# Performance work log

Hardware: AMD Instinct MI355X
Metric: run time of the kernel (lower is better)

The kernel has to match this reference:

```python
"""One inference step of a hybrid diffusion / flow-matching backbone (4 interleaved layers).

Layer pattern (layer i uses mixer i mod 3, every layer followed by a SwiGLU FFN):
  layer 0: A chunked gMLP spatial-gating mixer
  layer 1: B grouped-query attention (qk RMSNorm, 2-D axial rotary on latent tokens)
  layer 2: C multi-scale centred pooling mixer
  layer 3: A chunked gMLP spatial-gating mixer
Every sub-layer uses sandwich RMSNorm and adaLN shift/scale/gate from SiLU(cond) @ W_mod[l] + b_mod[l];
cond = c for latent tokens, the learned constant c_ctx for context tokens.

Group (i) context pass : x_prompt (BATCH, SEQ, D_MODEL) -> y_prompt (BATCH, SEQ, D_MODEL), context reads only context.
Group (ii) denoising    : x_sample (DEC_BATCH, DEC_SEQ, D_MODEL), c (DEC_BATCH, D_MODEL),
                          cache_k / cache_v (DEC_BATCH, N_B_LAYERS, PAST_LEN, N_KV_HEADS, HEAD_DIM)
                          -> y_sample (DEC_BATCH, DEC_SEQ, D_MODEL); latent queries attend in one softmax to
                          all latent keys (rotary) plus all cached context keys (no position).

Returns (y_prompt, y_sample, state_k, state_v) with
  state_k, state_v : (BATCH, N_B_LAYERS, SEQ, N_KV_HEADS, HEAD_DIM)  context keys (after qk-norm, no rotary) / values
                     of every attention layer, same layout as cache_k / cache_v.
"""
import jax, jax.numpy as jnp
from jax import lax

D_MODEL = 2048
BATCH = 32
SEQ = 256
DEPTH = 4
DEC_BATCH = 8
DEC_SEQ = 4096
PAST_LEN = 512

GRID_W = 64
N_MIXERS = 3
N_A_LAYERS = (DEPTH + 2) // 3
N_B_LAYERS = (DEPTH + 1) // 3
N_C_LAYERS = DEPTH // 3
CHUNK = 128
A_WIDTH = D_MODEL
A_GROUPS = 8
A_GROUP_DIM = A_WIDTH // A_GROUPS
HEAD_DIM = 128
N_Q_HEADS = D_MODEL // HEAD_DIM
N_KV_HEADS = 4
Q_PER_KV = N_Q_HEADS // N_KV_HEADS
Q_BLOCK = 128
ROPE_THETA = 10000.0
ROPE_AXIS_DIM = HEAD_DIM // 2
POOL_WINDOWS = (2, 4, 8, 16)
POOL_GROUP_DIM = D_MODEL // len(POOL_WINDOWS)
FFN_HIDDEN = -(-8 * D_MODEL // (3 * 256)) * 256
N_MOD = 6
EPS = 1e-6


def _rms(x, g):
    xf = x.astype(jnp.float32)
    y = xf * lax.rsqrt(jnp.mean(xf * xf, axis=-1, keepdims=True) + EPS)
    return (y * g.astype(jnp.float32)).astype(x.dtype)


def _swiglu(h, w_gu, w_down):
    gu = h @ w_gu
    g, u = gu[..., :FFN_HIDDEN], gu[..., FFN_HIDDEN:]
    return (jax.nn.silu(g) * u) @ w_down


def _chunk_gmlp(h, w_in, g_v, w_s, b_s, w_out):
    B, T, _ = h.shape
    a = h @ w_in
    u, v = a[..., :A_WIDTH], a[..., A_WIDTH:]
    v = _rms(v, g_v).reshape(B, T // CHUNK, CHUNK, A_GROUPS, A_GROUP_DIM)
    s = jnp.einsum('gpq,bnqge->bnpge', w_s, v) + b_s.T[None, None, :, :, None]
    return (u * s.reshape(B, T, A_WIDTH)) @ w_out


def _pool_mixer(h, w_pool, scale):
    B, T, D = h.shape
    hf = h.astype(jnp.float32)
    cs = jnp.concatenate([jnp.zeros((B, 1, D), jnp.float32), jnp.cumsum(hf, axis=1)], axis=1)
    t = jnp.arange(T)
    outs = []
    for j, w in enumerate(POOL_WINDOWS):
        lo = jnp.clip(t - w // 2, 0, T)
        hi = jnp.clip(t + w // 2, 0, T)
        sl = slice(j * POOL_GROUP_DIM, (j + 1) * POOL_GROUP_DIM)
        cnt = (hi - lo).astype(jnp.float32)[None, :, None]
        outs.append((cs[:, hi, sl] - cs[:, lo, sl]) / cnt - hf[:, :, sl])
    p = jnp.stack(outs, axis=2).astype(h.dtype)
    y = jnp.einsum('btgc,gcd->btgd', p, w_pool).reshape(B, T, D)
    return y * scale


def _rope_2d(x):
    T = x.shape[1]
    t = jnp.arange(T)
    n_rows = T // GRID_W
    row = jnp.minimum(t // GRID_W, n_rows - 1).astype(jnp.float32)
    col = (t % GRID_W).astype(jnp.float32)
    inv = jnp.power(ROPE_THETA, -jnp.arange(0, ROPE_AXIS_DIM, 2, dtype=jnp.float32) / ROPE_AXIS_DIM)
    ang = jnp.concatenate([row[:, None] * inv, col[:, None] * inv], axis=-1)
    ang = ang.reshape((1, T) + (1,) * (x.ndim - 3) + (HEAD_DIM // 2,))
    cos, sin = jnp.cos(ang), jnp.sin(ang)
    xr = x.astype(jnp.float32).reshape(x.shape[:-1] + (HEAD_DIM // 2, 2))
    x1, x2 = xr[..., 0], xr[..., 1]
    out = jnp.stack([x1 * cos - x2 * sin, x1 * sin + x2 * cos], axis=-1)
    return out.reshape(x.shape).astype(x.dtype)


def _qkv(h, w_qkv, q_norm, k_norm):
    B, T, _ = h.shape
    qkv = h @ w_qkv
    nq, nk = N_Q_HEADS * HEAD_DIM, N_KV_HEADS * HEAD_DIM
    q = qkv[..., :nq].reshape(B, T, N_KV_HEADS, Q_PER_KV, HEAD_DIM)
    k = qkv[..., nq:nq + nk].reshape(B, T, N_KV_HEADS, HEAD_DIM)
    v = qkv[..., nq + nk:].reshape(B, T, N_KV_HEADS, HEAD_DIM)
    return _rms(q, q_norm), _rms(k, k_norm), v


def _attend(q, k, v):
    B, T = q.shape[:2]
    nb = T // Q_BLOCK
    qb = q.reshape(B, nb, Q_BLOCK, N_KV_HEADS, Q_PER_KV, HEAD_DIM).swapaxes(0, 1)
    scale = HEAD_DIM ** -0.5

    def one(qi):
        s = jnp.einsum('bqhgd,bkhd->bhgqk', qi, k).astype(jnp.float32) * scale
        p = jax.nn.softmax(s, axis=-1).astype(v.dtype)
        return jnp.einsum('bhgqk,bkhd->bqhgd', p, v)

    o = lax.map(one, qb)
    return o.swapaxes(0, 1).reshape(B, T, N_Q_HEADS * HEAD_DIM)


def _trunk(x, cond, cache_k, cache_v, p):
    latent = cache_k is not None
    Bc = cond.shape[0]
    ia = ib = ic = 0
    new_k, new_v = [], []
    for l in range(DEPTH):
        mod = (jax.nn.silu(cond) @ p['w_mod'][l] + p['b_mod'][l]).reshape(Bc, 1, N_MOD, D_MODEL)
        h = _rms(x, p['norm_mix_pre'][l]) * (1 + mod[:, :, 1]) + mod[:, :, 0]
        kind = l % N_MIXERS
        if kind == 0:
            m = _chunk_gmlp(h, p['a_w_in'][ia], p['a_norm_v'][ia], p['a_w_s'][ia], p['a_b_s'][ia], p['a_w_out'][ia])
            ia += 1
        elif kind == 1:
            q, k, v = _qkv(h, p['b_w_qkv'][ib], p['b_q_norm'][ib], p['b_k_norm'][ib])
            if latent:
                q, k = _rope_2d(q), _rope_2d(k)
                k_all = jnp.concatenate([k, cache_k[:, ib].astype(k.dtype)], axis=1)
                v_all = jnp.concatenate([v, cache_v[:, ib].astype(v.dtype)], axis=1)
                o = _attend(q, k_all, v_all)
            else:
                new_k.append(k)
                new_v.append(v)
                o = _attend(q, k, v)
            m = o @ p['b_w_o'][ib]
            ib += 1
        else:
            m = _pool_mixer(h, p['c_w_pool'][ic], p['c_scale'][ic])
            ic += 1
        x = x + mod[:, :, 2] * _rms(m, p['norm_mix_post'][l])
        h = _rms(x, p['norm_ffn_pre'][l]) * (1 + mod[:, :, 4]) + mod[:, :, 3]
        f = _swiglu(h, p['f_w_gu'][l], p['f_w_down'][l])
        x = x + mod[:, :, 5] * _rms(f, p['norm_ffn_post'][l])
    if latent:
        return x, None, None
    return x, jnp.stack(new_k, axis=1), jnp.stack(new_v, axis=1)


def setup_inputs(seed: int = 0) -> dict:
    key = jax.random.key(seed)
    ks = jax.random.split(key, 26)
    n = lambda k, shape, s: jax.random.normal(k, shape, jnp.float32) * s
    D = D_MODEL
    qkv_out = (N_Q_HEADS + 2 * N_KV_HEADS) * HEAD_DIM
    kv_shape = (DEC_BATCH, N_B_LAYERS, PAST_LEN, N_KV_HEADS, HEAD_DIM)
    return {
        'x_prompt': n(ks[0], (BATCH, SEQ, D), 1.0),
        'x_sample': n(ks[1], (DEC_BATCH, DEC_SEQ, D), 1.0),
        'cache_k': n(ks[2], kv_shape, 1.0),
        'cache_v': n(ks[3], kv_shape, 1.0),
        'c': n(ks[4], (DEC_BATCH, D), 1.0),
        'c_ctx': n(ks[5], (D,), 1.0),
        'w_mod': n(ks[6], (DEPTH, D, N_MOD * D), D ** -0.5),
        'b_mod': n(ks[7], (DEPTH, N_MOD * D), 0.01),
        'norm_mix_pre': 1.0 + n(ks[8], (DEPTH, D), 0.02),
        'norm_mix_post': 1.0 + n(ks[9], (DEPTH, D), 0.02),
        'norm_ffn_pre': 1.0 + n(ks[10], (DEPTH, D), 0.02),
        'norm_ffn_post': 1.0 + n(ks[11], (DEPTH, D), 0.02),
        'a_w_in': n(ks[12], (N_A_LAYERS, D, 2 * A_WIDTH), D ** -0.5),
        'a_norm_v': 1.0 + n(ks[13], (N_A_LAYERS, A_WIDTH), 0.02),
        'a_w_s': n(ks[14], (N_A_LAYERS, A_GROUPS, CHUNK, CHUNK), CHUNK ** -0.5),
        'a_b_s': 1.0 + n(ks[15], (N_A_LAYERS, A_GROUPS, CHUNK), 0.02),
        'a_w_out': n(ks[16], (N_A_LAYERS, A_WIDTH, D), A_WIDTH ** -0.5),
        'b_w_qkv': n(ks[17], (N_B_LAYERS, D, qkv_out), D ** -0.5),
        'b_q_norm': 1.0 + n(ks[18], (N_B_LAYERS, HEAD_DIM), 0.02),
        'b_k_norm': 1.0 + n(ks[19], (N_B_LAYERS, HEAD_DIM), 0.02),
        'b_w_o': n(ks[20], (N_B_LAYERS, N_Q_HEADS * HEAD_DIM, D), (N_Q_HEADS * HEAD_DIM) ** -0.5),
        'c_w_pool': n(ks[21], (N_C_LAYERS, len(POOL_WINDOWS), POOL_GROUP_DIM, POOL_GROUP_DIM), POOL_GROUP_DIM ** -0.5),
        'c_scale': 1.0 + n(ks[22], (N_C_LAYERS, D), 0.1),
        'f_w_gu': n(ks[23], (DEPTH, D, 2 * FFN_HIDDEN), D ** -0.5),
        'f_w_down': n(ks[24], (DEPTH, FFN_HIDDEN, D), FFN_HIDDEN ** -0.5),
    }


def reference(x_prompt, x_sample, cache_k, cache_v, c, c_ctx, w_mod, b_mod,
              norm_mix_pre, norm_mix_post, norm_ffn_pre, norm_ffn_post,
              a_w_in, a_norm_v, a_w_s, a_b_s, a_w_out,
              b_w_qkv, b_q_norm, b_k_norm, b_w_o,
              c_w_pool, c_scale, f_w_gu, f_w_down):
    p = {
        'w_mod': w_mod, 'b_mod': b_mod,
        'norm_mix_pre': norm_mix_pre, 'norm_mix_post': norm_mix_post,
        'norm_ffn_pre': norm_ffn_pre, 'norm_ffn_post': norm_ffn_post,
        'a_w_in': a_w_in, 'a_norm_v': a_norm_v, 'a_w_s': a_w_s, 'a_b_s': a_b_s, 'a_w_out': a_w_out,
        'b_w_qkv': b_w_qkv, 'b_q_norm': b_q_norm, 'b_k_norm': b_k_norm, 'b_w_o': b_w_o,
        'c_w_pool': c_w_pool, 'c_scale': c_scale, 'f_w_gu': f_w_gu, 'f_w_down': f_w_down,
    }
    y_prompt, state_k, state_v = _trunk(x_prompt, c_ctx[None, :], None, None, p)
    y_sample, _, _ = _trunk(x_sample, c, cache_k, cache_v, p)
    return (y_prompt, y_sample, state_k, state_v)
```

## Files before the change

### kernel.hip

```cpp
#include <hip/hip_runtime.h>
#include <cstdio>
#include <cstdint>

#ifndef MK_ONE_LAUNCH
#define MK_ONE_LAUNCH 1
#endif

#define GAS __attribute__((address_space(1)))
#define LAS __attribute__((address_space(3)))
typedef unsigned short bf16_t;
typedef short bf16x8 __attribute__((ext_vector_type(8)));
typedef short s16x4 __attribute__((ext_vector_type(4)));
typedef float f32x2 __attribute__((ext_vector_type(2)));
typedef float f32x4 __attribute__((ext_vector_type(4)));
typedef float f32x8 __attribute__((ext_vector_type(8)));
typedef float f32x16 __attribute__((ext_vector_type(16)));
typedef unsigned u32x2 __attribute__((ext_vector_type(2)));
typedef unsigned u32x4 __attribute__((ext_vector_type(4)));

constexpr int DM = 2048, FFH = 5632, NCTX = 8192, NLAT = 32768, MTOK = NCTX + NLAT;
constexpr int LAT_B = 8, LAT_T = 4096, PAST = 512, KV_T = LAT_T + PAST;
constexpr int KVROWS = NCTX + LAT_B * KV_T;
constexpr int NCOND = 9, NMOD = 6, MODW = NMOD * DM;
constexpr float EPS = 1e-6f;
// ... 443 lines not shown
            xb_add(&bar[XB_XGEN(b.x)], 1u);
            asm volatile("s_waitcnt vmcnt(0)" ::: "memory");
        } else {
            XB_SPIN(xb_ld(&bar[XB_XGEN(b.x)]) == gen, bar);
            __builtin_amdgcn_fence(__ATOMIC_ACQUIRE, "agent");
            asm volatile("s_waitcnt vmcnt(0)" ::: "memory");
        }
    }
    __syncthreads();
}

struct Args { const float* in[25]; float* out; unsigned char* ws; int ph_lo, ph_hi; };
enum { I_XP = 0, I_XS, I_CK, I_CV, I_C, I_CCTX, I_WMOD, I_BMOD, I_NMPRE, I_NMPOST, I_NFPRE, I_NFPOST, I_AWIN, I_ANV, I_AWS, I_ABS, I_AWOUT,
       I_BWQKV, I_BQN, I_BKN, I_BWO, I_CWP, I_CSC, I_FWGU, I_FWDN };
constexpr int NPHASE = 35;

__device__ __forceinline__ void tr_item(const float* W, int K, int N, bf16_t* WT, int mode, LAS float* scr, int item, int lane) {
    const int nblk = N / 32, kb = item / nblk, nb = item % nblk, k0 = 64 * kb, n0 = 32 * nb;
    int d0 = n0;
    if (mode == 1) d0 = n0 < FFH ? (n0 / 128) * 256 + (n0 % 128) : ((n0 - FFH) / 128) * 256 + 128 + ((n0 - FFH) % 128);
    float tv_[32];
#pragma unroll
    for (int i = 0; i < 32; ++i) { const int kk = 2 * i + (lane >> 5); tv_[i] = __builtin_nontemporal_load(W + (size_t)(k0 + kk) * N + n0 + (lane & 31)); }
#pragma unroll
    for (int i = 0; i < 32; ++i) { const int kk = 2 * i + (lane >> 5); scr[kk * 33 + (lane & 31)] = tv_[i]; }
    asm volatile("s_waitcnt lgkmcnt(0)" ::: "memory");
    const int c = lane & 7;
#pragma unroll
    for (int j = 0; j < 4; ++j) { const int n = (lane >> 3) + 8 * j; const LAS float* s = scr + (8 * c) * 33 + n;
        u32x4 o; o.x = cvt_pk_bf16(s[0 * 33], s[1 * 33]); o.y = cvt_pk_bf16(s[2 * 33], s[3 * 33]); o.z = cvt_pk_bf16(s[4 * 33], s[5 * 33]); o.w = cvt_pk_bf16(s[6 * 33], s[7 * 33]);
        __builtin_nontemporal_store(o, (u32x4*)(WT + (size_t)(d0 + n) * K + k0 + 8 * c)); }
    asm volatile("s_waitcnt lgkmcnt(0)" ::: "memory");
}
__device__ __forceinline__ void tr_matrix(const float* W, int K, int N, bf16_t* WT, int mode, LAS float* scr, int gw, int ngw, int lane) {
    const int nitems = (K / 64) * (N / 32);
    for (int it = gw; it < nitems; it += ngw) tr_item(W, K, N, WT, mode, scr, it, lane);
}

__global__ void __launch_bounds__(NTHR, 2) fwd(Args args) {
    extern __shared__ __attribute__((aligned(16))) unsigned char lds_raw[];
    LAS unsigned char* lds = (LAS unsigned char*)lds_raw;
    typedef const __attribute__((address_space(4))) unsigned char* kptr_t;
    const int G = gridDim.x, bid = blockIdx.x;
    const int vcu = __builtin_amdgcn_readfirstlane((G % 8 == 0) ? (bid % 8) * (G / 8) + bid / 8 : bid);
    const int lo = args.ph_lo, hi = args.ph_hi;
    {
        const int tid0 = threadIdx.x;
        for (int u = tid0; u < (LDS_BYTES - RING_BYTES) / 4; u += NTHR) ((LAS unsigned*)(lds + RING_BYTES))[u] = 0u;
        __syncthreads();
    }
    XcdBarrier bar; bar.bar = (unsigned*)(args.ws + WS_CTL) + CW_BAR; bar.x = 0; bar.st = (volatile LAS unsigned*)(lds + MISC_OFF + 32);
    if (hi - lo > 1) bar = xcd_barrier_post((unsigned*)(args.ws + WS_CTL) + CW_BAR, (volatile LAS unsigned*)(lds + MISC_OFF + 32));

#define KARG_IN(i) (*(const float* const __attribute__((address_space(4)))*)(kp + 8 * (i)))
#define PH_BEGIN(id) if (lo <= (id) && (id) < hi) { \
    kptr_t kp = (kptr_t)__builtin_amdgcn_kernarg_segment_ptr(); asm volatile("" : "+s"(kp)); \
    unsigned char* ws = *(unsigned char* const __attribute__((address_space(4)))*)(kp + 8 * 26); float* OUT = *(float* const __attribute__((address_space(4)))*)(kp + 8 * 25); \
    int tid = threadIdx.x; asm volatile("" : "+v"(tid)); const int lane = tid & 63, wave = __builtin_amdgcn_readfirstlane(tid >> 6); (void)lane; (void)wave; (void)OUT; (void)ws;
#define PH_END(id) if ((id) + 1 < hi) xcd_barrier(bar); }
#define MODP ((float*)(ws + WS_MODP))
#define MOD ((float*)(ws + WS_MOD))
#define ROPE ((f32x2*)(ws + WS_ROPE))
#define VSS ((float*)(ws + WS_VSS))
#define WGU ((bf16_t*)(ws + WS_WGU))
#define WDN ((bf16_t*)(ws + WS_WDN))
#define WIN ((bf16_t*)(ws + WS_WIN))
#define WOUT ((bf16_t*)(ws + WS_WOUT))
#define WQKV ((bf16_t*)(ws + WS_WQKV))
#define WO ((bf16_t*)(ws + WS_WO))
#define WPOOL ((bf16_t*)(ws + WS_WPOOL))
#define HB ((bf16_t*)(ws + WS_H))
#define MB ((bf16_t*)(ws + WS_MB))
#define BIG ((bf16_t*)(ws + WS_BIG))
#define UB BIG
#define VBUF ((bf16_t*)(ws + WS_BIG + BIG_V))
#define QB BIG
#define KRAW ((bf16_t*)(ws + WS_BIG + BIG_KR))
#define VRAW ((bf16_t*)(ws + WS_BIG + BIG_VR))
#define KB ((bf16_t*)(ws + WS_KB))
#define VB ((bf16_t*)(ws + WS_VB))
#define XB ((bf16_t*)(ws + WS_XB))

    PH_BEGIN(0)
    {
        const int gw = vcu * NWAVES + wave, ngw = G * NWAVES;
        LAS float* scr = (LAS float*)(lds + wave * 16384);
        for (int l = 0; l < 4; ++l) {
            tr_matrix(KARG_IN(I_FWGU) + (size_t)l * DM * 2 * FFH, DM, 2 * FFH, WGU + (size_t)l * 2 * FFH * DM, 1, scr, gw, ngw, lane);
            tr_matrix(KARG_IN(I_FWDN) + (size_t)l * FFH * DM, FFH, DM, WDN + (size_t)l * DM * FFH, 0, scr, gw, ngw, lane);
        }
        for (int l = 0; l < 2; ++l) {
            tr_matrix(KARG_IN(I_AWIN) + (size_t)l * DM * 2 * DM, DM, 2 * DM, WIN + (size_t)l * 2 * DM * DM, 0, scr, gw, ngw, lane);
            tr_matrix(KARG_IN(I_AWOUT) + (size_t)l * DM * DM, DM, DM, WOUT + (size_t)l * DM * DM, 0, scr, gw, ngw, lane);
        }
        tr_matrix(KARG_IN(I_BWQKV), DM, 3072, WQKV, 0, scr, gw, ngw, lane);
        tr_matrix(KARG_IN(I_BWO), DM, DM, WO, 0, scr, gw, ngw, lane);
        for (int gq = 0; gq < 4; ++gq) tr_matrix(KARG_IN(I_CWP) + (size_t)gq * 512 * 512, 512, 512, WPOOL + (size_t)gq * 512 * 512, 0, scr, gw, ngw, lane);
        __syncthreads();
        LAS float* sl = (LAS float*)lds;
        for (int i = tid; i < NCOND * DM; i += NTHR) { const int b = i / DM, k = i % DM; const float c = b == 0 ? KARG_IN(I_CCTX)[k] : KARG_IN(I_C)[(b - 1) * DM + k]; sl[i] = c / (1.0f + expf(-c)); }
        __syncthreads();
        for (int it = vcu; it < 4 * 24 * 8; it += G) {
            const int l = it / 192, cb = (it % 192) / 8, ks = it % 8, col = cb * 512 + tid;
            float acc[NCOND];
#pragma unroll
            for (int b = 0; b < NCOND; ++b) acc[b] = 0.f;
            const float* wp = KARG_IN(I_WMOD) + ((size_t)l * DM + ks * 256) * MODW + col;
#pragma unroll 8
            for (int k4 = 0; k4 < 64; ++k4) {
                const float w0 = __builtin_nontemporal_load(wp + (size_t)(4 * k4 + 0) * MODW), w1 = __builtin_nontemporal_load(wp + (size_t)(4 * k4 + 1) * MODW), w2 = __builtin_nontemporal_load(wp + (size_t)(4 * k4 + 2) * MODW), w3 = __builtin_nontemporal_load(wp + (size_t)(4 * k4 + 3) * MODW);
#pragma unroll
                for (int b = 0; b < NCOND; ++b) { const f32x4 s4 = *(const LAS f32x4*)(sl + b * DM + ks * 256 + 4 * k4); acc[b] += (s4[0] * w0 + s4[1] * w1) + (s4[2] * w2 + s4[3] * w3); }
            }
#pragma unroll
            for (int b = 0; b < NCOND; ++b) MODP[((size_t)(l * 8 + ks) * NCOND + b) * MODW + col] = acc[b];
        }
        for (size_t i = (size_t)bid * NTHR + tid; i < (size_t)2 * LAT_B * PAST * 64; i += (size_t)G * NTHR) {
            const int which = (int)(i / ((size_t)LAT_B * PAST * 64)); const size_t j = i % ((size_t)LAT_B * PAST * 64);
            const int b = (int)(j / (PAST * 64)), s = (int)((j / 64) % PAST), c8 = (int)(j % 64) * 8;
            const float* src = KARG_IN(which ? I_CV : I_CK) + ((size_t)(b * PAST + s) * 512 + c8);
            const f32x4 a = __builtin_nontemporal_load((const f32x4*)src), bb = __builtin_nontemporal_load((const f32x4*)(src + 4));
            u32x4 w; w.x = cvt_pk_bf16(a[0], a[1]); w.y = cvt_pk_bf16(a[2], a[3]); w.z = cvt_pk_bf16(bb[0], bb[1]); w.w = cvt_pk_bf16(bb[2], bb[3]);
            *(u32x4*)((which ? VB : KB) + ((size_t)(NCTX + b * KV_T + LAT_T + s) * 512 + c8)) = w;
        }
        if (bid == 0) for (int i = tid; i < 64 * 32; i += NTHR) { const int pos = i / 32, j = i % 32; const float inv = powf(10000.0f, -(float)(2 * j) / 64.0f); const float ang = (float)pos * inv;
            ROPE[i] = (f32x2){cosf(ang), sinf(ang)}; }
        __syncthreads();
    }
    PH_END(0)

    PH_BEGIN(1)
    for (int i = bid * NTHR + tid; i < 4 * NCOND * MODW; i += G * NTHR) {
        const int l = i / (NCOND * MODW), b = (i / MODW) % NCOND, j = i % MODW;
        float s = KARG_IN(I_BMOD)[l * MODW + j];
#pragma unroll
        for (int ks = 0; ks < 8; ++ks) s += MODP[((size_t)(l * 8 + ks) * NCOND + b) * MODW + j];
        MOD[i] = s;
    }
    PH_END(1)

    for (int l = 0; l <= 4; ++l) {
        const int kind = l % 3, ia = l / 3, pbase = 2 + 8 * l;
        for (int half = 0; half < 2; ++half) {
            if (half == 1 && l == 4) break;
            const int pid = half == 0 ? (l == 4 ? 34 : pbase) : pbase + 5;
            if (half == 1) {
                if (kind == 0) {
                    PH_BEGIN(pbase + 1)
                    { pg8::Gemm g{HB, WIN + (size_t)ia * 2 * DM * DM, DM, DM, DM, 31}; pg8::StaticOrder S; S.init(MTOK, 2 * DM, G, bid);
                      pg8::EpiUV E{UB, VBUF, VSS}; pg8::gemm_phase<pg8::EpiUV, pg8::StaticOrder>(lds, g, S, E, tid); }
                    PH_END(pbase + 1)
                    PH_BEGIN(pbase + 2)
                    {
                        constexpr int NUH = (MTOK / 128) * 16, S_OFF = 32768, S_STRIDE = 264;
                        const int H = wave >> 2, ht = tid & 255, pr = wave & 3, r32 = lane & 31, hh = lane >> 5;
                        LAS unsigned char* Lh = lds + H * 66560;
                        LAS float* rsb = (LAS float*)(lds + 133120 + H * 1024);
                        LAS float* bgl = (LAS float*)(lds + 135168 + H * 1024);
                        const float* Ws = KARG_IN(I_AWS) + (size_t)ia * 8 * 128 * 128; const float* Bs = KARG_IN(I_ABS) + (size_t)ia * 8 * 128; const float* Gv = KARG_IN(I_ANV) + (size_t)ia * DM;
                        const int ustart = vcu * 2 + H, ustride = 2 * G, nmax = (NUH + ustride - 1) / ustride;
                        const int sr = ht >> 4, sc = (ht & 15) * 8;
#define GATE_BAR() do { asm volatile("s_waitcnt lgkmcnt(0)" ::: "memory"); __builtin_amdgcn_s_barrier(); asm volatile("" ::: "memory"); } while (0)
#define GATE_RS(UU, BUF) do { if (ht < 128) { const f32x4* vp4 = (const f32x4*)(VSS + (size_t)(((UU) >> 4) * 128 + ht) * 32); float sq = 0.f; \
                                _Pragma("unroll") for (int i = 0; i < 8; ++i) { const f32x4 t4 = vp4[i]; sq += (t4[0] + t4[1]) + (t4[2] + t4[3]); } \
                                rsb[(BUF) * 128 + ht] = 1.0f / sqrtf(sq * (1.0f / DM) + EPS); } } while (0)
#define GATE_SC8(V, R) ({ const u32x4 w_ = __builtin_bit_cast(u32x4, (V)); u32x4 o_; o_.x = cvt_pk_bf16(bflo(w_.x) * (R), bfhi(w_.x) * (R)); o_.y = cvt_pk_bf16(bflo(w_.y) * (R), bfhi(w_.y) * (R)); \
                                o_.z = cvt_pk_bf16(bflo(w_.z) * (R), bfhi(w_.z) * (R)); o_.w = cvt_pk_bf16(bflo(w_.w) * (R), bfhi(w_.w) * (R)); __builtin_bit_cast(bf16x8, o_); })
                        int cur_key = -1; bool have_prev = false; size_t pgo = 0;
                        if (ustart < NUH) GATE_RS(ustart, 0);
                        __syncthreads();
                        if (H == 1) GATE_BAR();
                        for (int it = 0; it < nmax; ++it) {
                            const int u = ustart + it * ustride; const bool valid = u < NUH;
                            const int n = u >> 4, gq = (u >> 1) & 7, hf = u & 1, row0 = n * 128;
                            if (valid && (u & 15) != cur_key) {
                                cur_key = u & 15;
                                if (ht < 128) bgl[ht] = Bs[gq * 128 + ht]; else bgl[ht] = Gv[gq * 256 + hf * 128 + (ht - 128)];
                            }
                            { const int un = u + ustride; if (un < NUH) GATE_RS(un, (it + 1) & 1); }
                            if (have_prev) {
#pragma unroll
                                for (int i_ = 0; i_ < 8; ++i_) { const int ci = ht + i_ * 256, pp_ = ci >> 4, ch = ci & 15;
                                    const LAS u32x2* sp = (const LAS u32x2*)(Lh + S_OFF + pp_ * S_STRIDE + ch * 16); const u32x2 s0 = sp[0], s1 = sp[1];
                                    const size_t go = pgo + (size_t)pp_ * DM + ch * 8; const u32x4 uw = __builtin_nontemporal_load((const u32x4*)(UB + go)); u32x4 ow;
                                    ow.x = cvt_pk_bf16(bflo(uw.x) * bflo(s0.x), bfhi(uw.x) * bfhi(s0.x)); ow.y = cvt_pk_bf16(bflo(uw.y) * bflo(s0.y), bfhi(uw.y) * bfhi(s0.y));
                                    ow.z = cvt_pk_bf16(bflo(uw.z) * bflo(s1.x), bfhi(uw.z) * bfhi(s1.x)); ow.w = cvt_pk_bf16(bflo(uw.w) * bflo(s1.y), bfhi(uw.w) * bfhi(s1.y));
                                    *(u32x4*)(HB + go) = ow; }
                                have_prev = false;
                            }
                            if (valid) {
                                const LAS float* rsc = rsb + (it & 1) * 128;
                                const bf16_t* src = VBUF + (size_t)(row0 + sr) * DM + gq * 256 + hf * 128 + sc;
#pragma unroll
                                for (int kt = 0; kt < 2; ++kt)
#pragma unroll
                                    for (int j = 0; j < 4; ++j) { const int q = kt * 64 + sr + 16 * j;
                                        const bf16x8 v = __builtin_nontemporal_load((const bf16x8*)(src + (size_t)(kt * 64 + 16 * j) * DM));
                                        *(LAS bf16x8*)(Lh + kt * 16384 + att::v_st(sr + 16 * j, sc)) = GATE_SC8(v, rsc[q]); }
                            }
                            GATE_BAR();
                            if (valid) {
                                f32x16 o[4] = {};
#pragma unroll
                                for (int kt = 0; kt < 2; ++kt) {
                                    bf16x8 paW[4]; const float* wrow = Ws + ((size_t)gq * 128 + 32 * pr + r32) * 128 + kt * 64 + 8 * hh;
#pragma unroll
                                    for (int s2 = 0; s2 < 4; ++s2) { const f32x4 wa = *(const f32x4*)(wrow + 16 * s2), wb = *(const f32x4*)(wrow + 16 * s2 + 4);
                                        u32x4 w; w.x = cvt_pk_bf16(wa[0], wa[1]); w.y = cvt_pk_bf16(wa[2], wa[3]); w.z = cvt_pk_bf16(wb[0], wb[1]); w.w = cvt_pk_bf16(wb[2], wb[3]);
                                        paW[s2] = __builtin_bit_cast(bf16x8, w); }
                                    const int vb = (int)(unsigned)(uintptr_t)(Lh + kt * 16384) + att::v_rd_base(lane);
                                    att::pv_d0(o, vb, paW[0], paW[1], paW[2], paW[3]);
                                }
                                float gvr[4];
#pragma unroll
                                for (int d0 = 0; d0 < 4; ++d0) gvr[d0] = bgl[128 + d0 * 32 + r32];
#pragma unroll
                                for (int r = 0; r < 16; ++r) { const int pp = 32 * pr + att::crow(r, hh); const float bs = bgl[pp];
#pragma unroll
                                    for (int d0 = 0; d0 < 4; ++d0) *(LAS unsigned short*)(Lh + S_OFF + pp * S_STRIDE + (d0 * 32 + r32) * 2) = f2bf(o[d0][r] * gvr[d0] + bs); }
                                have_prev = true; pgo = (size_t)row0 * DM + gq * 256 + hf * 128;
                            }
                            GATE_BAR();
                        }
                        if (have_prev) {
#pragma unroll
                            for (int i_ = 0; i_ < 8; ++i_) { const int ci = ht + i_ * 256, pp_ = ci >> 4, ch = ci & 15;
                                const LAS u32x2* sp = (const LAS u32x2*)(Lh + S_OFF + pp_ * S_STRIDE + ch * 16); const u32x2 s0 = sp[0], s1 = sp[1];
                                const size_t go = pgo + (size_t)pp_ * DM + ch * 8; const u32x4 uw = __builtin_nontemporal_load((const u32x4*)(UB + go)); u32x4 ow;
                                ow.x = cvt_pk_bf16(bflo(uw.x) * bflo(s0.x), bfhi(uw.x) * bfhi(s0.x)); ow.y = cvt_pk_bf16(bflo(uw.y) * bflo(s0.y), bfhi(uw.y) * bfhi(s0.y));
                                ow.z = cvt_pk_bf16(bflo(uw.z) * bflo(s1.x), bfhi(uw.z) * bfhi(s1.x)); ow.w = cvt_pk_bf16(bflo(uw.w) * bflo(s1.y), bfhi(uw.w) * bfhi(s1.y));
                                *(u32x4*)(HB + go) = ow; }
                        }
                        if (H == 0) GATE_BAR();
                        __syncthreads();
#undef GATE_BAR
#undef GATE_RS
#undef GATE_SC8
                    }
                    PH_END(pbase + 2)
                } else if (kind == 1) {
                    PH_BEGIN(pbase + 1)
                    { pg8::Gemm g{HB, WQKV, DM, DM, DM, 31}; pg8::StaticOrder S; S.init(MTOK, 3072, G, bid);
                      pg8::EpiQKV E{QB, KRAW, VB, OUT + OUT_SV}; pg8::gemm_phase<pg8::EpiQKV, pg8::StaticOrder>(lds, g, S, E, tid); }
                    PH_END(pbase + 1)
                    PH_BEGIN(pbase + 2)
                    {
                        const float* kn = KARG_IN(I_BKN);
                        for (int u = vcu; u < MTOK / 32; u += G) {
                            for (int rr = 0; rr < 4; ++rr) {
                                const int r = u * 32 + wave * 4 + rr; const bool lat = r >= NCTX;
                                int kvrow = r, prow = 0, pcol = 0;
                                if (lat) { const int b = (r - NCTX) >> 12, t = (r - NCTX) & 4095; kvrow = NCTX + b * KV_T + t; prow = t >> 6; pcol = t & 63; }
                                {
                                    const u32x4 w = __builtin_nontemporal_load((const u32x4*)(KRAW + (size_t)r * 512 + lane * 8)); float x[8];
                                    x[0] = bflo(w.x); x[1] = bfhi(w.x); x[2] = bflo(w.y); x[3] = bfhi(w.y); x[4] = bflo(w.z); x[5] = bfhi(w.z); x[6] = bflo(w.w); x[7] = bfhi(w.w);
                                    float ss = 0.f;
#pragma unroll
                                    for (int i = 0; i < 8; ++i) ss += x[i] * x[i];
                                    ss = row16_sum(ss);
                                    const float rstd = 1.0f / sqrtf(ss * (1.0f / 128.0f) + EPS); const int l16 = lane & 15;
#pragma unroll
                                    for (int i = 0; i < 8; ++i) x[i] = x[i] * rstd * kn[l16 * 8 + i];
                                    if (lat) { const f32x2* cs = ROPE + (l16 < 8 ? prow : pcol) * 32 + ((l16 * 4) & 31);
#pragma unroll
                                        for (int ii = 0; ii < 4; ++ii) { const f32x2 c = cs[ii]; const float x1 = x[2 * ii], x2 = x[2 * ii + 1]; x[2 * ii] = x1 * c.x - x2 * c.y; x[2 * ii + 1] = x1 * c.y + x2 * c.x; } }
                                    u32x4 o; o.x = cvt_pk_bf16(x[0], x[1]); o.y = cvt_pk_bf16(x[2], x[3]); o.z = cvt_pk_bf16(x[4], x[5]); o.w = cvt_pk_bf16(x[6], x[7]);
                                    *(u32x4*)(KB + (size_t)kvrow * 512 + lane * 8) = o;
                                    if (!lat) { float* sk = OUT + OUT_SK + (size_t)r * 512 + lane * 8; *(f32x4*)sk = (f32x4){x[0], x[1], x[2], x[3]}; *(f32x4*)(sk + 4) = (f32x4){x[4], x[5], x[6], x[7]}; }
                                }
                            }
                        }
                    }
                    PH_END(pbase + 2)
                    PH_BEGIN(pbase + 3)
                    {
                        char* ldsg = (char*)lds_raw;
                        for (int s = vcu; s < 2048 + 512; s += G) {
                            int qrow, kvrow0, h, kvh, seq, t0q;
                            if (s < 2048) {
                                int pidx, uip;
                                if (G == 256) { const int i = s >> 8, v = s & 255, x = v >> 5, j = v & 31; pidx = x * 4 + (i >> 1); uip = (i & 1) * 32 + j; } else { pidx = s >> 6; uip = s & 63; }
                                const int b = pidx >> 2, qb = uip & 15; kvh = pidx & 3; h = kvh * 4 + (uip >> 4);
                                qrow = NCTX + b * LAT_T + qb * 256; kvrow0 = NCTX + b * KV_T; seq = KV_T; t0q = qb * 256;
                            } else {
                                const int id = s - 2048, b = id >> 4; h = id & 15; kvh = h >> 2; qrow = b * 256; kvrow0 = qrow; seq = 256; t0q = -1;
                            }
                            const size_t qoff = (size_t)__builtin_amdgcn_readfirstlane(qrow) * DM + (size_t)__builtin_amdgcn_readfirstlane(h * 128);
                            const size_t koff = (size_t)__builtin_amdgcn_readfirstlane(kvrow0) * 512 + (size_t)__builtin_amdgcn_readfirstlane(kvh * 128);
                            seq = __builtin_amdgcn_readfirstlane(seq);
                            const bf16_t* qp = QB + qoff; bf16_t* op = HB + qoff; const bf16_t* kkp = KB + koff; const bf16_t* vp = VB + koff;
                            att::attn_dense_body(qp, kkp, vp, op, seq, (LAS char*)lds, tid, KARG_IN(I_BQN), ROPE, __builtin_amdgcn_readfirstlane(t0q));
                            __syncthreads();
                        }
                    }
                    PH_END(pbase + 3)
                } else {
                    PH_BEGIN(pbase + 1)
                    {
                        for (int u = vcu; u < MTOK / 32; u += G) {
                            const int r0 = u * 32 + wave * 4;
                            int base, T; if (r0 < NCTX) { base = r0 & ~255; T = 256; } else { base = NCTX + ((r0 - NCTX) & ~4095); T = LAT_T; }
                            const int t0 = r0 - base;
#define POOL_GRP(GI) { constexpr int W = 2 << (GI), HW = W / 2, NR = 3 + W; const int col = (GI) * 512 + lane * 8; u32x4 v[NR]; \
                                _Pragma("unroll") for (int i = 0; i < NR; ++i) { const int t = t0 - HW + i; v[i] = (t >= 0 && t < T) ? *(const u32x4*)(HB + (size_t)(base + t) * DM + col) : (u32x4){0u, 0u, 0u, 0u}; } \
                                _Pragma("unroll") for (int rr = 0; rr < 4; ++rr) { const int t = t0 + rr; const int lo_ = t - HW > 0 ? t - HW : 0, hi_ = t + HW < T ? t + HW : T; const float ic = 1.0f / (float)(hi_ - lo_); \
                                    float s[8] = {0.f, 0.f, 0.f, 0.f, 0.f, 0.f, 0.f, 0.f}; \
                                    _Pragma("unroll") for (int k = 0; k < W; ++k) { const u32x4 w = v[rr + k]; s[0] += bflo(w.x); s[1] += bfhi(w.x); s[2] += bflo(w.y); s[3] += bfhi(w.y); s[4] += bflo(w.z); s[5] += bfhi(w.z); s[6] += bflo(w.w); s[7] += bfhi(w.w); } \
                                    const u32x4 c = v[rr + HW]; u32x4 o; \
                                    o.x = cvt_pk_bf16(s[0] * ic - bflo(c.x), s[1] * ic - bfhi(c.x)); o.y = cvt_pk_bf16(s[2] * ic - bflo(c.y), s[3] * ic - bfhi(c.y)); \
                                    o.z = cvt_pk_bf16(s[4] * ic - bflo(c.z), s[5] * ic - bfhi(c.z)); o.w = cvt_pk_bf16(s[6] * ic - bflo(c.w), s[7] * ic - bfhi(c.w)); \
                                    *(u32x4*)(BIG + (size_t)(r0 + rr) * DM + col) = o; } }
                            POOL_GRP(0) POOL_GRP(1) POOL_GRP(2) POOL_GRP(3)
#undef POOL_GRP
                        }
                    }
                    PH_END(pbase + 1)
                }
                PH_BEGIN(pbase + 4)
                {
                    pg8::Gemm g; pg8::EpiM E{MB, DM, nullptr};
                    if (kind == 0) g = pg8::Gemm{HB, WOUT + (size_t)ia * DM * DM, DM, DM, DM, 31};
                    else if (kind == 1) g = pg8::Gemm{HB, WO, DM, DM, DM, 31};
                    else { g = pg8::Gemm{BIG, WPOOL, DM, 512, 512, 1}; E.cscale = KARG_IN(I_CSC); }
                    pg8::StaticOrder S; S.init(MTOK, DM, G, bid);
                    pg8::gemm_phase<pg8::EpiM, pg8::StaticOrder>(lds, g, S, E, tid);
                }
                PH_END(pbase + 4)
            }
            PH_BEGIN(pid)
            {
                const bool has_post = !(half == 0 && l == 0), has_pre = !(half == 0 && l == 4);
                const int lp = half == 0 ? l - 1 : l;
                const float* gate = MOD + (size_t)(lp < 0 ? 0 : lp) * NCOND * MODW + (half == 0 ? 5 : 2) * DM;
                const float* gpost = KARG_IN(half == 0 ? I_NFPOST : I_NMPOST) + (size_t)(lp < 0 ? 0 : lp) * DM;
                const int lq = l > 3 ? 3 : l;
                const float* shiftp = MOD + (size_t)lq * NCOND * MODW + (half == 0 ? 0 : 3) * DM;
                const float* scalep = MOD + (size_t)lq * NCOND * MODW + (half == 0 ? 1 : 4) * DM;
                const float* gpre = KARG_IN(half == 0 ? I_NMPRE : I_NFPRE) + (size_t)lq * DM;
                const bool x_from_in = (l == 0);
                LAS float* vec = (LAS float*)lds;
                int cur_c = -1;
                for (int u = vcu; u < MTOK / 32; u += G) {
                    const int rb = u * 32; const int c = rb < NCTX ? 0 : 1 + ((rb - NCTX) >> 12);
                    if (c != cur_c) {
                        __syncthreads();
                        { const int cc = 4 * tid, jv = cc >> 9, wi = cc & 511, ln = wi >> 3, hf = (wi & 7) >> 2, li = ((jv * 2 + hf) * 64 + ln) * 4;
                          f32x4 gav = {0.f, 0.f, 0.f, 0.f}, sbv = {0.f, 0.f, 0.f, 0.f}, shv = {0.f, 0.f, 0.f, 0.f};
                          if (has_post) gav = *(const f32x4*)(gate + (size_t)c * MODW + cc) * *(const f32x4*)(gpost + cc);
                          if (has_pre) { sbv = *(const f32x4*)(gpre + cc) * (*(const f32x4*)(scalep + (size_t)c * MODW + cc) + 1.0f); shv = *(const f32x4*)(shiftp + (size_t)c * MODW + cc); }
                          *(LAS f32x4*)(vec + li) = gav; *(LAS f32x4*)(vec + 2048 + li) = sbv; *(LAS f32x4*)(vec + 4096 + li) = shv; }
                        cur_c = c;
                        __syncthreads();
                    }
#define NR_UNPK(W, LO, HI) do { LO = (f32x4){bflo((W).x), bfhi((W).x), bflo((W).y), bfhi((W).y)}; HI = (f32x4){bflo((W).z), bfhi((W).z), bflo((W).w), bfhi((W).w)}; } while (0)
#define NR_ROW(X, MW, R) do { \
                        if (has_post) { float ss = 0.f; f32x4 mv[8]; \
                            _Pragma("unroll") for (int j = 0; j < 4; ++j) { NR_UNPK(MW[j], mv[2 * j], mv[2 * j + 1]); } \
                            _Pragma("unroll") for (int k = 0; k < 8; ++k) ss += (mv[k][0] * mv[k][0] + mv[k][1] * mv[k][1]) + (mv[k][2] * mv[k][2] + mv[k][3] * mv[k][3]); \
                            ss = wave_sum(ss); const float rstd = 1.0f / sqrtf(ss * (1.0f / DM) + EPS); \
                            _Pragma("unroll") for (int k = 0; k < 8; ++k) { const f32x4 gav = *(const LAS f32x4*)(vec + (k * 64 + lane) * 4); X[k] = X[k] + gav * (mv[k] * rstd); } \
                            if (has_pre) { _Pragma("unroll") for (int j = 0; j < 4; ++j) { u32x4 xw_; xw_.x = cvt_pk_bf16(X[2 * j][0], X[2 * j][1]); xw_.y = cvt_pk_bf16(X[2 * j][2], X[2 * j][3]); xw_.z = cvt_pk_bf16(X[2 * j + 1][0], X[2 * j + 1][1]); xw_.w = cvt_pk_bf16(X[2 * j + 1][2], X[2 * j + 1][3]); \
                                    __builtin_nontemporal_store(xw_, (u32x4*)(XB + (size_t)(R) * DM + 512 * j + 8 * lane)); } } \
                            else { _Pragma("unroll") for (int k = 0; k < 8; ++k) __builtin_nontemporal_store(X[k], (f32x4*)(OUT + (size_t)(R) * DM + 512 * (k >> 1) + 8 * lane + 4 * (k & 1))); } } \
                        if (has_pre) { float ss = 0.f; \
                            _Pragma("unroll") for (int k = 0; k < 8; ++k) ss += (X[k][0] * X[k][0] + X[k][1] * X[k][1]) + (X[k][2] * X[k][2] + X[k][3] * X[k][3]); \
                            ss = wave_sum(ss); const float rstd = 1.0f / sqrtf(ss * (1.0f / DM) + EPS); \
                            _Pragma("unroll") for (int j = 0; j < 4; ++j) { \
                                const f32x4 sb0 = *(const LAS f32x4*)(vec + 2048 + ((2 * j) * 64 + lane) * 4), sb1 = *(const LAS f32x4*)(vec + 2048 + ((2 * j + 1) * 64 + lane) * 4); \
                                const f32x4 sh0 = *(const LAS f32x4*)(vec + 4096 + ((2 * j) * 64 + lane) * 4), sh1 = *(const LAS f32x4*)(vec + 4096 + ((2 * j + 1) * 64 + lane) * 4); \
                                const f32x4 h0 = X[2 * j] * rstd * sb0 + sh0, h1 = X[2 * j + 1] * rstd * sb1 + sh1; u32x4 w_; \
                                w_.x = cvt_pk_bf16(h0[0], h0[1]); w_.y = cvt_pk_bf16(h0[2], h0[3]); w_.z = cvt_pk_bf16(h1[0], h1[1]); w_.w = cvt_pk_bf16(h1[2], h1[3]); \
                                *(u32x4*)(HB + (size_t)(R) * DM + 512 * j + 8 * lane) = w_; } } } while (0)
                    if (x_from_in) {
#pragma unroll 1
                        for (int pass = 0; pass < 2; ++pass) {
                            const int r = rb + wave * 4 + pass * 2;
                            f32x4 xa[8], xb[8]; u32x4 ma[4], mb[4];
                            const float* xr = r < NCTX ? KARG_IN(I_XP) + (size_t)r * DM : KARG_IN(I_XS) + (size_t)(r - NCTX) * DM;
#pragma unroll
                            for (int k = 0; k < 8; ++k) { xa[k] = __builtin_nontemporal_load((const f32x4*)(xr + 512 * (k >> 1) + 8 * lane + 4 * (k & 1))); xb[k] = __builtin_nontemporal_load((const f32x4*)(xr + DM + 512 * (k >> 1) + 8 * lane + 4 * (k & 1))); }
                            if (has_post) {
#pragma unroll
                                for (int j = 0; j < 4; ++j) { ma[j] = __builtin_nontemporal_load((const u32x4*)(MB + (size_t)r * DM + 512 * j + 8 * lane)); mb[j] = __builtin_nontemporal_load((const u32x4*)(MB + (size_t)(r + 1) * DM + 512 * j + 8 * lane)); }
                            } else {
#pragma unroll
                                for (int j = 0; j < 4; ++j) { ma[j] = (u32x4){0u, 0u, 0u, 0u}; mb[j] = (u32x4){0u, 0u, 0u, 0u}; }
                            }
                            NR_ROW(xa, ma, r); NR_ROW(xb, mb, r + 1);
                        }
                    } else {
// ... 71 lines not shown
```

Before: 14.39 ms.

## Restructure gMLP gate phase with async LDS DMA and folded RMS scaling

Replaces the two-half-block gate phase with a single whole-block loop. V tiles are now prefetched with global_load_lds DMA into double-buffered LDS, and the spatial weight is staged once per group key in LDS. The per-row RMS normalization is folded into the weight operand instead of rescaling V, and RMS factors are computed in batches of 16 units. The aim is to overlap V loads with MFMA work and drop register-staged V scaling. In exchange it adds manual vmcnt bookkeeping and a more complex LDS map, which risks stalls or correctness subtleties.

```diff
diff --git a/kernel.hip b/kernel.hip
--- a/kernel.hip
+++ b/kernel.hip
@@ -619,90 +619,79 @@
                     PH_END(pbase + 1)
                     PH_BEGIN(pbase + 2)
                     {
-                        constexpr int NUH = (MTOK / 128) * 16, S_OFF = 32768, S_STRIDE = 264;
-                        const int H = wave >> 2, ht = tid & 255, pr = wave & 3, r32 = lane & 31, hh = lane >> 5;
-                        LAS unsigned char* Lh = lds + H * 66560;
-                        LAS float* rsb = (LAS float*)(lds + 133120 + H * 1024);
-                        LAS float* bgl = (LAS float*)(lds + 135168 + H * 1024);
+                        constexpr int NUH = (MTOK / 128) * 16, W_OFF = 65536, W_STRIDE = 272, S_OFF = W_OFF + 128 * W_STRIDE, S_STRIDE = 264, BG_OFF = S_OFF + 128 * S_STRIDE, RS_OFF = BG_OFF + 1024, RSN = 16;
+                        static_assert(RS_OFF + RSN * 512 <= MISC_OFF, "gate LDS map");
+                        LAS float* rsb = (LAS float*)(lds + RS_OFF); LAS float* bgl = (LAS float*)(lds + BG_OFF);
                         const float* Ws = KARG_IN(I_AWS) + (size_t)ia * 8 * 128 * 128; const float* Bs = KARG_IN(I_ABS) + (size_t)ia * 8 * 128; const float* Gv = KARG_IN(I_ANV) + (size_t)ia * DM;
-                        const int ustart = vcu * 2 + H, ustride = 2 * G, nmax = (NUH + ustride - 1) / ustride;
-                        const int sr = ht >> 4, sc = (ht & 15) * 8;
-#define GATE_BAR() do { asm volatile("s_waitcnt lgkmcnt(0)" ::: "memory"); __builtin_amdgcn_s_barrier(); asm volatile("" ::: "memory"); } while (0)
-#define GATE_RS(UU, BUF) do { if (ht < 128) { const f32x4* vp4 = (const f32x4*)(VSS + (size_t)(((UU) >> 4) * 128 + ht) * 32); float sq = 0.f; \
-                                _Pragma("unroll") for (int i = 0; i < 8; ++i) { const f32x4 t4 = vp4[i]; sq += (t4[0] + t4[1]) + (t4[2] + t4[3]); } \
-                                rsb[(BUF) * 128 + ht] = 1.0f / sqrtf(sq * (1.0f / DM) + EPS); } } while (0)
-#define GATE_SC8(V, R) ({ const u32x4 w_ = __builtin_bit_cast(u32x4, (V)); u32x4 o_; o_.x = cvt_pk_bf16(bflo(w_.x) * (R), bfhi(w_.x) * (R)); o_.y = cvt_pk_bf16(bflo(w_.y) * (R), bfhi(w_.y) * (R)); \
-                                o_.z = cvt_pk_bf16(bflo(w_.z) * (R), bfhi(w_.z) * (R)); o_.w = cvt_pk_bf16(bflo(w_.w) * (R), bfhi(w_.w) * (R)); __builtin_bit_cast(bf16x8, o_); })
-                        int cur_key = -1; bool have_prev = false; size_t pgo = 0;
-                        if (ustart < NUH) GATE_RS(ustart, 0);
+                        const int r32 = lane & 31, hh = lane >> 5, pr = wave & 3, eh = wave >> 2, wu = __builtin_amdgcn_readfirstlane(wave);
+                        int voV[4];
+#pragma unroll
+                        for (int i = 0; i < 4; ++i) { const int j = (wu & 3) * 4 + i, blk = 2 * j + (lane >> 5), within = lane & 31, kk = (blk >> 2) * 8 + (within >> 2), c8 = (blk & 3) * 4 + (within & 3);
+                            const int k = (kk & ~0xC) | ((kk & 4) << 1) | ((kk & 8) >> 1);
+                            voV[i] = ((wu >> 2) * 64 + k) * DM + c8 * 8; }
+#define GATE_DMA(SRC, VO, LOFF) do { _Pragma("unroll") for (int i_ = 0; i_ < 4; ++i_) \
+                                __builtin_amdgcn_global_load_lds((const unsigned*)((SRC) + (VO)[i_]), (LAS unsigned*)(lds + (LOFF) + wu * 4096 + i_ * 1024), 16, 0, 0); } while (0)
+#define GATE_BASE(UU) ((size_t)(((UU) >> 4) * 128) * DM + (((UU) >> 1) & 7) * 256 + ((UU) & 1) * 128)
+                        int cur_key = -1, it = 0;
+                        if (vcu < NUH) GATE_DMA(VBUF + GATE_BASE(vcu), voV, 0);
+                        for (int u = vcu; u < NUH; u += G, ++it) {
+                            const int gq = (u >> 1) & 7, hf = u & 1, un = u + G < NUH ? u + G : u; const size_t base = GATE_BASE(u);
+                            const int itr = it % RSN;
+                            if (itr == 0) {
+#pragma unroll 1
+                                for (int j = 0; j < RSN; ++j) { const int uu = u + j * G;
+                                    if (uu < NUH) { const f32x4* vp4 = (const f32x4*)(VSS + (size_t)((uu >> 4) * 128 + (tid >> 2)) * 32) + (tid & 3) * 2; const f32x4 a0 = vp4[0], a1 = vp4[1];
+                                        float sq = ((a0[0] + a0[1]) + (a0[2] + a0[3])) + ((a1[0] + a1[1]) + (a1[2] + a1[3])); sq += __shfl_xor(sq, 1); sq += __shfl_xor(sq, 2);
+                                        if ((tid & 3) == 0) rsb[j * 128 + (tid >> 2)] = 1.0f / sqrtf(sq * (1.0f / DM) + EPS); } }
+                            }
+                            if ((u & 15) != cur_key) { cur_key = u & 15;
+                                if (tid < 128) bgl[tid] = Bs[gq * 128 + tid]; else if (tid < 256) bgl[tid] = Gv[gq * 256 + hf * 128 + (tid - 128)];
+                                const float* wrow = Ws + ((size_t)gq * 128 + (tid >> 2)) * 128 + (tid & 3) * 32;
+#pragma unroll
+                                for (int c = 0; c < 4; ++c) { const f32x4 wa = *(const f32x4*)(wrow + c * 8), wb = *(const f32x4*)(wrow + c * 8 + 4); u32x4 w;
+                                    w.x = cvt_pk_bf16(wa[0], wa[1]); w.y = cvt_pk_bf16(wa[2], wa[3]); w.z = cvt_pk_bf16(wb[0], wb[1]); w.w = cvt_pk_bf16(wb[2], wb[3]);
+                                    *(LAS u32x4*)(lds + W_OFF + (tid >> 2) * W_STRIDE + (tid & 3) * 64 + c * 16) = w; } }
+                            if (it == 0) asm volatile("s_waitcnt vmcnt(0)" ::: "memory"); else asm volatile("s_waitcnt vmcnt(4)" ::: "memory");
+                            asm volatile("s_waitcnt lgkmcnt(0)" ::: "memory"); __builtin_amdgcn_s_barrier(); asm volatile("" ::: "memory");
+                            u32x4 uw[4];
+#pragma unroll
+                            for (int i_ = 0; i_ < 4; ++i_) { const int ci = tid + i_ * NTHR; uw[i_] = __builtin_nontemporal_load((const u32x4*)(UB + base + (size_t)(ci >> 4) * DM + (ci & 15) * 8)); }
+                            asm volatile("" ::: "memory");
+                            GATE_DMA(VBUF + GATE_BASE(un), voV, ((it + 1) & 1) * 32768);
+                            asm volatile("" ::: "memory");
+                            f32x16 o[2] = {};
+                            const LAS float* rsc = rsb + itr * 128;
+#pragma unroll
+                            for (int kt = 0; kt < 2; ++kt) {
+                                bf16x8 pa[4];
+#pragma unroll
+                                for (int s2 = 0; s2 < 4; ++s2) { const int q0 = kt * 64 + 16 * s2 + 8 * hh; const u32x4 wv = *(const LAS u32x4*)(lds + W_OFF + (32 * pr + r32) * W_STRIDE + q0 * 2);
+                                    const f32x4 ra = *(const LAS f32x4*)(rsc + q0), rb = *(const LAS f32x4*)(rsc + q0 + 4);
+                                    u32x4 w; w.x = cvt_pk_bf16(bflo(wv.x) * ra[0], bfhi(wv.x) * ra[1]); w.y = cvt_pk_bf16(bflo(wv.y) * ra[2], bfhi(wv.y) * ra[3]);
+                                    w.z = cvt_pk_bf16(bflo(wv.z) * rb[0], bfhi(wv.z) * rb[1]); w.w = cvt_pk_bf16(bflo(wv.w) * rb[2], bfhi(wv.w) * rb[3]);
+                                    pa[s2] = __builtin_bit_cast(bf16x8, w); }
+                                const int vb = (int)(unsigned)(uintptr_t)(lds + (it & 1) * 32768 + kt * 16384) + att::v_rd_base(lane) + eh * 1024;
+                                att::pv_one<0>(o[0], vb, pa[0], pa[1], pa[2], pa[3]); att::pv_one<1>(o[1], vb, pa[0], pa[1], pa[2], pa[3]);
+                            }
+                            { float gvr[2];
+#pragma unroll
+                              for (int i = 0; i < 2; ++i) gvr[i] = bgl[128 + eh * 64 + i * 32 + r32];
+#pragma unroll
+                              for (int r = 0; r < 16; ++r) { const int pp = 32 * pr + att::crow(r, hh); const float bs = bgl[pp];
+#pragma unroll
+                                for (int i = 0; i < 2; ++i) *(LAS unsigned short*)(lds + S_OFF + pp * S_STRIDE + (eh * 64 + i * 32 + r32) * 2) = f2bf(o[i][r] * gvr[i] + bs); } }
+                            asm volatile("s_waitcnt lgkmcnt(0)" ::: "memory"); __builtin_amdgcn_s_barrier(); asm volatile("" ::: "memory");
+#pragma unroll
+                            for (int i_ = 0; i_ < 4; ++i_) { const int ci = tid + i_ * NTHR, pp_ = ci >> 4, ch = ci & 15;
+                                const LAS u32x2* sp = (const LAS u32x2*)(lds + S_OFF + pp_ * S_STRIDE + ch * 16); const u32x2 s0 = sp[0], s1 = sp[1]; const u32x4 uq = uw[i_]; u32x4 ow;
+                                ow.x = cvt_pk_bf16(bflo(uq.x) * bflo(s0.x), bfhi(uq.x) * bfhi(s0.x)); ow.y = cvt_pk_bf16(bflo(uq.y) * bflo(s0.y), bfhi(uq.y) * bfhi(s0.y));
+                                ow.z = cvt_pk_bf16(bflo(uq.z) * bflo(s1.x), bfhi(uq.z) * bfhi(s1.x)); ow.w = cvt_pk_bf16(bflo(uq.w) * bflo(s1.y), bfhi(uq.w) * bfhi(s1.y));
+                                *(u32x4*)(HB + base + (size_t)pp_ * DM + ch * 8) = ow; }
+                        }
+                        asm volatile("s_waitcnt vmcnt(0)" ::: "memory");
                         __syncthreads();
-                        if (H == 1) GATE_BAR();
-                        for (int it = 0; it < nmax; ++it) {
-                            const int u = ustart + it * ustride; const bool valid = u < NUH;
-                            const int n = u >> 4, gq = (u >> 1) & 7, hf = u & 1, row0 = n * 128;
-                            if (valid && (u & 15) != cur_key) {
-                                cur_key = u & 15;
-                                if (ht < 128) bgl[ht] = Bs[gq * 128 + ht]; else bgl[ht] = Gv[gq * 256 + hf * 128 + (ht - 128)];
-                            }
-                            { const int un = u + ustride; if (un < NUH) GATE_RS(un, (it + 1) & 1); }
-                            if (have_prev) {
-#pragma unroll
-                                for (int i_ = 0; i_ < 8; ++i_) { const int ci = ht + i_ * 256, pp_ = ci >> 4, ch = ci & 15;
-                                    const LAS u32x2* sp = (const LAS u32x2*)(Lh + S_OFF + pp_ * S_STRIDE + ch * 16); const u32x2 s0 = sp[0], s1 = sp[1];
-                                    const size_t go = pgo + (size_t)pp_ * DM + ch * 8; const u32x4 uw = __builtin_nontemporal_load((const u32x4*)(UB + go)); u32x4 ow;
-                                    ow.x = cvt_pk_bf16(bflo(uw.x) * bflo(s0.x), bfhi(uw.x) * bfhi(s0.x)); ow.y = cvt_pk_bf16(bflo(uw.y) * bflo(s0.y), bfhi(uw.y) * bfhi(s0.y));
-                                    ow.z = cvt_pk_bf16(bflo(uw.z) * bflo(s1.x), bfhi(uw.z) * bfhi(s1.x)); ow.w = cvt_pk_bf16(bflo(uw.w) * bflo(s1.y), bfhi(uw.w) * bfhi(s1.y));
-                                    *(u32x4*)(HB + go) = ow; }
-                                have_prev = false;
-                            }
-                            if (valid) {
-                                const LAS float* rsc = rsb + (it & 1) * 128;
-                                const bf16_t* src = VBUF + (size_t)(row0 + sr) * DM + gq * 256 + hf * 128 + sc;
-#pragma unroll
-                                for (int kt = 0; kt < 2; ++kt)
-#pragma unroll
-                                    for (int j = 0; j < 4; ++j) { const int q = kt * 64 + sr + 16 * j;
-                                        const bf16x8 v = __builtin_nontemporal_load((const bf16x8*)(src + (size_t)(kt * 64 + 16 * j) * DM));
-                                        *(LAS bf16x8*)(Lh + kt * 16384 + att::v_st(sr + 16 * j, sc)) = GATE_SC8(v, rsc[q]); }
-                            }
-                            GATE_BAR();
-                            if (valid) {
-                                f32x16 o[4] = {};
-#pragma unroll
-                                for (int kt = 0; kt < 2; ++kt) {
-                                    bf16x8 paW[4]; const float* wrow = Ws + ((size_t)gq * 128 + 32 * pr + r32) * 128 + kt * 64 + 8 * hh;
-#pragma unroll
-                                    for (int s2 = 0; s2 < 4; ++s2) { const f32x4 wa = *(const f32x4*)(wrow + 16 * s2), wb = *(const f32x4*)(wrow + 16 * s2 + 4);
-                                        u32x4 w; w.x = cvt_pk_bf16(wa[0], wa[1]); w.y = cvt_pk_bf16(wa[2], wa[3]); w.z = cvt_pk_bf16(wb[0], wb[1]); w.w = cvt_pk_bf16(wb[2], wb[3]);
-                                        paW[s2] = __builtin_bit_cast(bf16x8, w); }
-                                    const int vb = (int)(unsigned)(uintptr_t)(Lh + kt * 16384) + att::v_rd_base(lane);
-                                    att::pv_d0(o, vb, paW[0], paW[1], paW[2], paW[3]);
-                                }
-                                float gvr[4];
-#pragma unroll
-                                for (int d0 = 0; d0 < 4; ++d0) gvr[d0] = bgl[128 + d0 * 32 + r32];
-#pragma unroll
-                                for (int r = 0; r < 16; ++r) { const int pp = 32 * pr + att::crow(r, hh); const float bs = bgl[pp];
-#pragma unroll
-                                    for (int d0 = 0; d0 < 4; ++d0) *(LAS unsigned short*)(Lh + S_OFF + pp * S_STRIDE + (d0 * 32 + r32) * 2) = f2bf(o[d0][r] * gvr[d0] + bs); }
-                                have_prev = true; pgo = (size_t)row0 * DM + gq * 256 + hf * 128;
-                            }
-                            GATE_BAR();
-                        }
-                        if (have_prev) {
-#pragma unroll
-                            for (int i_ = 0; i_ < 8; ++i_) { const int ci = ht + i_ * 256, pp_ = ci >> 4, ch = ci & 15;
-                                const LAS u32x2* sp = (const LAS u32x2*)(Lh + S_OFF + pp_ * S_STRIDE + ch * 16); const u32x2 s0 = sp[0], s1 = sp[1];
-                                const size_t go = pgo + (size_t)pp_ * DM + ch * 8; const u32x4 uw = __builtin_nontemporal_load((const u32x4*)(UB + go)); u32x4 ow;
-                                ow.x = cvt_pk_bf16(bflo(uw.x) * bflo(s0.x), bfhi(uw.x) * bfhi(s0.x)); ow.y = cvt_pk_bf16(bflo(uw.y) * bflo(s0.y), bfhi(uw.y) * bfhi(s0.y));
-                                ow.z = cvt_pk_bf16(bflo(uw.z) * bflo(s1.x), bfhi(uw.z) * bfhi(s1.x)); ow.w = cvt_pk_bf16(bflo(uw.w) * bflo(s1.y), bfhi(uw.w) * bfhi(s1.y));
-                                *(u32x4*)(HB + go) = ow; }
-                        }
-                        if (H == 0) GATE_BAR();
-                        __syncthreads();
-#undef GATE_BAR
-#undef GATE_RS
-#undef GATE_SC8
+#undef GATE_DMA
+#undef GATE_BASE
                     }
                     PH_END(pbase + 2)
                 } else if (kind == 1) {
```

After: 14.32 ms (median of 2 runs). Within noise of the previous version (-0.5%).
